# Performance work log

Hardware: AMD Instinct MI355X
Metric: run time of the kernel (lower is better)

The kernel has to match this reference:

```python
"""One inference step of a 4-layer hybrid decoder trunk (Hymba-style parallel head groups).

Each layer: sandwich-normed mixer sub-layer, then sandwich-normed SwiGLU FFN.
The mixer splits the mixing width (= D_MODEL) into two parallel head groups fed by ONE
combined input projection of the same pre-normed input:
  * sliding-window GQA (16 q heads, 4 kv heads, head_dim 64, window 128) with learned
    per-head attention sinks and a T5 relative-position bias (32 buckets, table shared
    by all layers), computed in banded 128-query blocks;
  * short gated convolution: y = B * conv3(C * h), depthwise causal width-3 conv.
Group outputs are concatenated and sent through ONE output projection.
16 learned meta tokens are prepended to prompt sequences (dropped from y_prompt).

Inputs:
  x_prompt   (BATCH, SEQ, D_MODEL)
  x_sample   (DEC_BATCH, DEC_SEQ, D_MODEL)
  cache_k    (DEPTH, DEC_BATCH, W_BUF, N_KV_HEADS, HEAD_DIM)   W_BUF = min(WINDOW, PAST_LEN)
  cache_v    (DEPTH, DEC_BATCH, W_BUF, N_KV_HEADS, HEAD_DIM)
  state_conv (DEPTH, DEC_BATCH, CONV_WIDTH-1, CONV_DIM)        last conv-input rows
  weights (see setup_inputs)
Outputs (tuple):
  y_prompt        (BATCH, SEQ, D_MODEL)
  y_sample        (DEC_BATCH, DEC_SEQ, D_MODEL)
  k_prompt        (DEPTH, BATCH, WINDOW, N_KV_HEADS, HEAD_DIM)   last WINDOW key rows
  v_prompt        (DEPTH, BATCH, WINDOW, N_KV_HEADS, HEAD_DIM)
  conv_prompt     (DEPTH, BATCH, CONV_WIDTH-1, CONV_DIM)
  k_sample        (DEPTH, DEC_BATCH, W_BUF, N_KV_HEADS, HEAD_DIM) updated window buffer
  v_sample        (DEPTH, DEC_BATCH, W_BUF, N_KV_HEADS, HEAD_DIM)
  conv_sample     (DEPTH, DEC_BATCH, CONV_WIDTH-1, CONV_DIM)
"""
import math
import jax, jax.numpy as jnp
from jax import lax

D_MODEL = 2048
BATCH = 4
SEQ = 2048
DEPTH = 4
DEC_BATCH = 32
DEC_SEQ = 1
PAST_LEN = 16384

HEAD_DIM = 64
ATTN_WIDTH = D_MODEL // 2
N_HEADS = ATTN_WIDTH // HEAD_DIM
N_KV_HEADS = N_HEADS // 4
GROUP = N_HEADS // N_KV_HEADS
Q_DIM = N_HEADS * HEAD_DIM
KV_DIM = N_KV_HEADS * HEAD_DIM
CONV_DIM = D_MODEL - ATTN_WIDTH
CONV_WIDTH = 3
MIX_DIM = Q_DIM + CONV_DIM
IN_DIM = Q_DIM + 2 * KV_DIM + 3 * CONV_DIM
WINDOW = 128
BLOCK = 128
NUM_BUCKETS = 32
MAX_DISTANCE = 128
N_META = 16
D_FF = ((8 * D_MODEL // 3 + 255) // 256) * 256
RMS_EPS = 1e-6
SCALE = HEAD_DIM ** -0.5


def rms_norm(x, g):
    xf = x.astype(jnp.float32)
    y = xf * lax.rsqrt(jnp.mean(xf * xf, axis=-1, keepdims=True) + RMS_EPS)
    return (y * g.astype(jnp.float32)).astype(x.dtype)


def t5_bucket(d):
    max_exact = NUM_BUCKETS // 2
    df = jnp.maximum(d, 1).astype(jnp.float32)
    large = max_exact + (jnp.log(df / max_exact) / math.log(MAX_DISTANCE / max_exact)
                         * (NUM_BUCKETS - max_exact)).astype(jnp.int32)
    large = jnp.minimum(large, NUM_BUCKETS - 1)
    return jnp.where(d < max_exact, d, large)


def rel_bias_lookup(table, d):
    b = table[t5_bucket(jnp.maximum(d, 0))]
    return jnp.transpose(b, (2, 0, 1)).reshape(N_KV_HEADS, GROUP, *d.shape).astype(jnp.float32)


def sink_softmax(s, sink):
    sk = sink.astype(jnp.float32).reshape(N_KV_HEADS, GROUP)[:, :, None, None]
    m = jnp.maximum(jnp.max(s, axis=-1, keepdims=True), sk)
    e = jnp.exp(s - m)
    return e / (jnp.sum(e, axis=-1, keepdims=True) + jnp.exp(sk - m))


def split_proj(z):
    o1 = Q_DIM
    o2 = o1 + KV_DIM
    o3 = o2 + KV_DIM
    o4 = o3 + CONV_DIM
    o5 = o4 + CONV_DIM
    return jnp.split(z, [o1, o2, o3, o4, o5], axis=-1)


def band_pattern(L):
    pad = (-L) % BLOCK
    nb = (L + pad) // BLOCK
    i = jnp.arange(BLOCK)[:, None]
    j = jnp.arange(2 * BLOCK)[None, :]
    d = BLOCK + i - j
    n = jnp.arange(nb)[:, None, None]
    k_abs = (n - 1) * BLOCK + j
    mask = (d >= 0) & (d <= WINDOW) & (k_abs >= pad)
    return d, mask


def swa_prompt(q, k, v, sink, bias, mask):
    B, L = q.shape[:2]
    pad = (-L) % BLOCK
    nb = (L + pad) // BLOCK
    qp = (jnp.pad(q, ((0, 0), (pad, 0), (0, 0))) * SCALE).reshape(
        B, nb, BLOCK, N_KV_HEADS, GROUP, HEAD_DIM)

    def band(t):
        tp = jnp.pad(t, ((0, 0), (pad, 0), (0, 0))).reshape(B, nb, BLOCK, N_KV_HEADS, HEAD_DIM)
        prev = jnp.pad(tp[:, :-1], ((0, 0), (1, 0), (0, 0), (0, 0), (0, 0)))
        return jnp.concatenate([prev, tp], axis=2)

    kk, vv = band(k), band(v)
    s = jnp.einsum('bnqkgd,bnskd->bnkgqs', qp, kk).astype(jnp.float32) + bias
    s = jnp.where(mask[None, :, None, None], s, -jnp.inf)
    p = sink_softmax(s, sink).astype(v.dtype)
    o = jnp.einsum('bnkgqs,bnskd->bnqkgd', p, vv).reshape(B, nb * BLOCK, Q_DIM)
    return o[:, pad:]


def swa_sample(q, k, v, kbuf, vbuf, sink, table):
    DB, T = q.shape[:2]
    WB = kbuf.shape[1]
    qs = (q * SCALE).reshape(DB, T, N_KV_HEADS, GROUP, HEAD_DIM)
    kk = jnp.concatenate([kbuf.astype(k.dtype), k.reshape(DB, T, N_KV_HEADS, HEAD_DIM)], axis=1)
    vv = jnp.concatenate([vbuf.astype(v.dtype), v.reshape(DB, T, N_KV_HEADS, HEAD_DIM)], axis=1)
    d = (WB + jnp.arange(T))[:, None] - jnp.arange(WB + T)[None, :]
    mask = (d >= 0) & (d <= WINDOW)
    s = jnp.einsum('btkgd,bskd->bkgts', qs, kk).astype(jnp.float32) + rel_bias_lookup(table, d)
    s = jnp.where(mask, s, -jnp.inf)
    p = sink_softmax(s, sink).astype(v.dtype)
    o = jnp.einsum('bkgts,bskd->btkgd', p, vv).reshape(DB, T, Q_DIM)
    return o, kk[:, -WB:], vv[:, -WB:]


def causal_conv(u_ext, w, T):
    return sum(w[i] * u_ext[:, i:i + T] for i in range(CONV_WIDTH))


def swiglu(x, wg, wu, wd):
    return (jax.nn.silu(x @ wg) * (x @ wu)) @ wd


def setup_inputs(seed: int = 0) -> dict:
    key = jax.random.key(seed)
    ks = jax.random.split(key, 20)
    W_BUF = min(WINDOW, PAST_LEN)
    nrm = jax.random.normal
    return {
        "x_prompt": nrm(ks[0], (BATCH, SEQ, D_MODEL), jnp.float32),
        "x_sample": nrm(ks[1], (DEC_BATCH, DEC_SEQ, D_MODEL), jnp.float32),
        "cache_k": nrm(ks[2], (DEPTH, DEC_BATCH, W_BUF, N_KV_HEADS, HEAD_DIM), jnp.float32),
        "cache_v": nrm(ks[3], (DEPTH, DEC_BATCH, W_BUF, N_KV_HEADS, HEAD_DIM), jnp.float32),
        "state_conv": nrm(ks[4], (DEPTH, DEC_BATCH, CONV_WIDTH - 1, CONV_DIM), jnp.float32),
        "meta_tokens": nrm(ks[5], (N_META, D_MODEL), jnp.float32),
        "rel_bias": 0.5 * nrm(ks[6], (NUM_BUCKETS, N_HEADS), jnp.float32),
        "w_in": nrm(ks[7], (DEPTH, D_MODEL, IN_DIM), jnp.float32) * D_MODEL ** -0.5,
        "conv_w": nrm(ks[8], (DEPTH, CONV_WIDTH, CONV_DIM), jnp.float32) * CONV_WIDTH ** -0.5,
        "attn_sinks": nrm(ks[9], (DEPTH, N_HEADS), jnp.float32),
        "w_out": nrm(ks[10], (DEPTH, MIX_DIM, D_MODEL), jnp.float32) * MIX_DIM ** -0.5,
        "norm_pre_mix": 1.0 + 0.05 * nrm(ks[11], (DEPTH, D_MODEL), jnp.float32),
        "norm_post_mix": 1.0 + 0.05 * nrm(ks[12], (DEPTH, D_MODEL), jnp.float32),
        "norm_pre_ffn": 1.0 + 0.05 * nrm(ks[13], (DEPTH, D_MODEL), jnp.float32),
        "norm_post_ffn": 1.0 + 0.05 * nrm(ks[14], (DEPTH, D_MODEL), jnp.float32),
        "w_gate": nrm(ks[15], (DEPTH, D_MODEL, D_FF), jnp.float32) * D_MODEL ** -0.5,
        "w_up": nrm(ks[16], (DEPTH, D_MODEL, D_FF), jnp.float32) * D_MODEL ** -0.5,
        "w_down": nrm(ks[17], (DEPTH, D_FF, D_MODEL), jnp.float32) * D_FF ** -0.5,
    }


def reference(x_prompt, x_sample, cache_k, cache_v, state_conv, meta_tokens, rel_bias,
              w_in, conv_w, attn_sinks, w_out, norm_pre_mix, norm_post_mix,
              norm_pre_ffn, norm_post_ffn, w_gate, w_up, w_down):
    B = x_prompt.shape[0]
    meta = jnp.broadcast_to(meta_tokens[None].astype(x_prompt.dtype), (B, N_META, D_MODEL))
    hp = jnp.concatenate([meta, x_prompt], axis=1)
    hs = x_sample
    L = hp.shape[1]
    T = hs.shape[1]
    d_band, mask_band = band_pattern(L)
    bias_band = rel_bias_lookup(rel_bias, d_band)

    kp_l, vp_l, cp_l, ks_l, vs_l, cs_l = [], [], [], [], [], []
    for l in range(DEPTH):
        xn = rms_norm(hp, norm_pre_mix[l])
        q, k, v, gb, gc, hc = split_proj(xn @ w_in[l])
        a = swa_prompt(q, k, v, attn_sinks[l], bias_band, mask_band)
        u = gc * hc
        u_ext = jnp.pad(u, ((0, 0), (CONV_WIDTH - 1, 0), (0, 0)))
        c = gb * causal_conv(u_ext, conv_w[l], L)
        mix = jnp.concatenate([a, c], axis=-1) @ w_out[l]
        hp = hp + rms_norm(mix, norm_post_mix[l])
        kp_l.append(k.reshape(B, L, N_KV_HEADS, HEAD_DIM)[:, -WINDOW:])
        vp_l.append(v.reshape(B, L, N_KV_HEADS, HEAD_DIM)[:, -WINDOW:])
        cp_l.append(u[:, -(CONV_WIDTH - 1):])
        hp = hp + rms_norm(swiglu(rms_norm(hp, norm_pre_ffn[l]), w_gate[l], w_up[l], w_down[l]),
                           norm_post_ffn[l])

        xn = rms_norm(hs, norm_pre_mix[l])
        q, k, v, gb, gc, hc = split_proj(xn @ w_in[l])
        a, kb_new, vb_new = swa_sample(q, k, v, cache_k[l], cache_v[l], attn_sinks[l], rel_bias)
        u = gc * hc
        u_ext = jnp.concatenate([state_conv[l].astype(u.dtype), u], axis=1)
        c = gb * causal_conv(u_ext, conv_w[l], T)
        mix = jnp.concatenate([a, c], axis=-1) @ w_out[l]
        hs = hs + rms_norm(mix, norm_post_mix[l])
        ks_l.append(kb_new)
        vs_l.append(vb_new)
        cs_l.append(u_ext[:, -(CONV_WIDTH - 1):])
        hs = hs + rms_norm(swiglu(rms_norm(hs, norm_pre_ffn[l]), w_gate[l], w_up[l], w_down[l]),
                           norm_post_ffn[l])

    y_prompt = hp[:, N_META:]
    y_sample = hs
    k_prompt = jnp.stack(kp_l)
    v_prompt = jnp.stack(vp_l)
    conv_prompt = jnp.stack(cp_l)
    k_sample = jnp.stack(ks_l)
    v_sample = jnp.stack(vs_l)
    conv_sample = jnp.stack(cs_l)
    return (y_prompt, y_sample, k_prompt, v_prompt, conv_prompt, k_sample, v_sample, conv_sample)
```

## Files before the change

kernel.hip:

```cpp
#include <hip/hip_runtime.h>
#include <hip/hip_cooperative_groups.h>
#include <cstdio>
#include <cstdint>
namespace cg = cooperative_groups;
#define REP_PRO 1
#define REP_MIX 1
#define REP_GIN 1
#define REP_GOUT 1
#define REP_GGU 1
#define REP_GDN 1
#define EXTRA_SYNC 0
#define GSYNC() do { xcd_barrier(xb); for (int e_ = 0; e_ < EXTRA_SYNC; ++e_) xcd_barrier(xb); } while (0)

#define LAS __attribute__((address_space(3)))
typedef unsigned short bf16_t;
typedef short bf16x8 __attribute__((ext_vector_type(8)));
typedef float f32x4 __attribute__((ext_vector_type(4)));
typedef float f32x2 __attribute__((ext_vector_type(2)));
typedef unsigned u32x4 __attribute__((ext_vector_type(4)));
typedef unsigned u32x2 __attribute__((ext_vector_type(2)));

constexpr int D = 2048, NBATCH = 4, SEQ = 2048, NMETA = 16, LSEQ = SEQ + NMETA, DEPTH = 4, DB = 32, WIN = 128;
constexpr int MPROMPT = NBATCH * LSEQ;
constexpr int MREAL = MPROMPT + DB;
constexpr int MP = 8448;
constexpr int INDIM = 4608, DFF = 5632, NGU = 2 * DFF, CDIM = 1024;
constexpr int ZQ = 0, ZK = 1024, ZV = 1280, ZGB = 1536, ZGC = 2560, ZHC = 3584;
constexpr float RMS_EPS = 1e-6f;
constexpr int NHEADS = 16;

constexpr size_t O_YP = 0, O_YS = 16777216, O_KP = 16842752, O_VP = 17367040, O_CP = 17891328, O_KS = 17924096, O_VS = 22118400, O_CS = 26312704;

constexpr size_t SZ_WIN = (size_t)INDIM * D * 2, SZ_WOUT = (size_t)D * D * 2, SZ_WGU = (size_t)NGU * D * 2, SZ_WDN = (size_t)D * DFF * 2;
constexpr size_t WS_WIN = 0;
constexpr size_t WS_WOUT = WS_WIN + DEPTH * SZ_WIN;
constexpr size_t WS_WGU = WS_WOUT + DEPTH * SZ_WOUT;
constexpr size_t WS_WDN = WS_WGU + DEPTH * SZ_WGU;
constexpr size_t WS_ZACT = WS_WDN + DEPTH * SZ_WDN;
constexpr size_t WS_MIXIN = WS_ZACT + (size_t)MP * DFF * 2;
constexpr size_t WS_MIXB = WS_MIXIN + (size_t)MP * D * 2;
constexpr size_t WS_MIXB1 = WS_MIXB + (size_t)MP * D * 2;
constexpr size_t WS_H = WS_MIXB1 + (size_t)MP * D * 2;
constexpr size_t WS_HB = WS_H + (size_t)MP * D * 4;
constexpr size_t WS_RS = WS_HB + (size_t)MP * D * 2;
constexpr size_t WS_BAR = WS_RS + (size_t)MP * 4;
constexpr size_t WS_END = WS_BAR + 16384;

constexpr int RING_BYTES = 131072, BIAS_OFF = RING_BYTES, LDS_BYTES = 147456;
constexpr int BIAS_STRIDE = 132;
constexpr int MISC_OFF = BIAS_OFF + NHEADS * BIAS_STRIDE * 4;

__device__ __forceinline__ unsigned cvt_pk_bf16(float lo, float hi) { unsigned r; asm volatile("v_cvt_pk_bf16_f32 %0, %1, %2" : "=v"(r) : "v"(lo), "v"(hi)); return r; }
__device__ __forceinline__ float bf_lo(unsigned u) { return __uint_as_float(u << 16); }
__device__ __forceinline__ float bf_hi(unsigned u) { return __uint_as_float(u & 0xffff0000u); }
__device__ __forceinline__ float wave_sum(float v) {
#pragma unroll
    for (int o = 1; o < 64; o <<= 1) v += __shfl_xor(v, o);
    return v;
}
__device__ __forceinline__ float wave_max(float v) {
#pragma unroll
    for (int o = 1; o < 64; o <<= 1) v = fmaxf(v, __shfl_xor(v, o));
    return v;
}
#define LDS_WAIT() asm volatile("s_waitcnt lgkmcnt(0)" ::: "memory")


#define XB_TMO      128
#define XB_XCNT(j)  (256  + 64 * (j))
#define XB_XSUB(j)  (1280 + 64 * (j))
#define XB_XGEN(j)  (2304 + 64 * (j))
#define XB_TOP      3328
#define XB_TOPGEN   3392
#define XCD_BAR_WORDS 3456
#define XB_SPIN_CAP (1u << 18)
__device__ __forceinline__ unsigned xb_ld(unsigned* p)              { return __hip_atomic_load(p, __ATOMIC_RELAXED, __HIP_MEMORY_SCOPE_AGENT); }
__device__ __forceinline__ unsigned xb_add(unsigned* p, unsigned v) { return __hip_atomic_fetch_add(p, v, __ATOMIC_RELAXED, __HIP_MEMORY_SCOPE_AGENT); }
__device__ __forceinline__ unsigned xb_xcc_id() { return (unsigned)__builtin_amdgcn_s_getreg((3 << 11) | 20) & 0xFu; }
#define XB_SPIN(cond, bar) do { unsigned _sp = 0; while (cond) { __builtin_amdgcn_s_sleep(1); \
    if ((++_sp & 255u) == 0u) { if (xb_ld(&(bar)[XB_TMO])) break; if (_sp > XB_SPIN_CAP) { atomicAdd(&(bar)[XB_TMO], 1u); break; } } } } while (0)
struct XcdBarrier { unsigned* bar; unsigned x; volatile LAS unsigned* st; };
__device__ __forceinline__ XcdBarrier xcd_barrier_post(unsigned* bar, volatile LAS unsigned* st) {
    XcdBarrier b; b.bar = bar; b.x = xb_xcc_id(); b.st = st;
    if (threadIdx.x == 0) (void)xb_add(&bar[XB_XCNT(b.x)], 1u);
    return b;
}
__device__ __forceinline__ void xcd_barrier_complete(unsigned* bar, unsigned x, unsigned& nloc, unsigned& nx) {
    const unsigned G = gridDim.x * gridDim.y * gridDim.z;
    unsigned sum, cnt, mine, sp = 0u;
    for (;;) {
        sum = 0u; cnt = 0u; mine = 0u;
#pragma unroll
        for (unsigned j = 0; j < 16; ++j) { const unsigned c = xb_ld(&bar[XB_XCNT(j)]); sum += c; cnt += (c > 0u) ? 1u : 0u; mine = (j == x) ? c : mine; }
        if (sum == G) break;
        __builtin_amdgcn_s_sleep(1);
        if ((++sp & 255u) == 0u) { if (xb_ld(&bar[XB_TMO])) break; if (sp > XB_SPIN_CAP) { atomicAdd(&bar[XB_TMO], 1u); break; } }
    }
    nloc = mine > 0u ? mine : 1u; nx = cnt > 0u ? cnt : 1u;
}
__device__ __forceinline__ void xcd_barrier(const XcdBarrier& b) {
    asm volatile("s_waitcnt vmcnt(0)" ::: "memory");
    __syncthreads();
    if (threadIdx.x == 0) {
        unsigned* bar = b.bar;
        __builtin_amdgcn_s_waitcnt(0);
        unsigned nloc = b.st[0], nx = b.st[1];
        if (nloc == 0u) { xcd_barrier_complete(bar, b.x, nloc, nx); b.st[0] = nloc; b.st[1] = nx; }
        const unsigned old = xb_add(&bar[XB_XSUB(b.x)], 1u);
        const unsigned gen = old / nloc;
        if (old + 1u == (gen + 1u) * nloc) {
            __builtin_amdgcn_fence(__ATOMIC_RELEASE, "agent");
            asm volatile("s_waitcnt vmcnt(0)" ::: "memory");
            const unsigned og = xb_add(&bar[XB_TOP], 1u);
            const unsigned tg = og / nx;
            if (og + 1u == (tg + 1u) * nx) xb_add(&bar[XB_TOPGEN], 1u);
            else XB_SPIN(xb_ld(&bar[XB_TOPGEN]) == tg, bar);
            __builtin_amdgcn_fence(__ATOMIC_ACQUIRE, "agent");
            xb_add(&bar[XB_XGEN(b.x)], 1u);
            asm volatile("s_waitcnt vmcnt(0)" ::: "memory");
        } else {
            XB_SPIN(xb_ld(&bar[XB_XGEN(b.x)]) == gen, bar);
            __builtin_amdgcn_fence(__ATOMIC_ACQUIRE, "agent");
            asm volatile("s_waitcnt vmcnt(0)" ::: "memory");
        }
    }
    __syncthreads();
// ... 112 lines not shown
                for (int n = 0; n < 2; ++n) acc[a][b][m][n] = (f32x4){0.f, 0.f, 0.f, 0.f};
    bf16x8 At[4][2], B0[2][2], B1[2][2];
    const char* cA = (const char*)g.A + (size_t)cur.pm * tstep + (size_t)cur.kt0 * kstep; const char* cB = (const char*)g.Bt + (size_t)cur.pn * tstep + (size_t)cur.kt0 * kstep;
    PG8_STAGE(PG8_SB(0, 0), cB, voffB); PG8_STAGE(PG8_SB(0, 1), cB + hstep, voffB); PG8_STAGE(PG8_SA(0, 0), cA, voffA); PG8_STAGE(PG8_SA(0, 1), cA + hstep, voffA);
    if (wr == 1) PG8_BAR;
    PG8_WAIT_V(2); PG8_BAR;
    PG8_STAGE(PG8_SB(1, 0), cB + kstep, voffB); PG8_STAGE(PG8_SA(1, 0), cA + kstep, voffA); PG8_STAGE(PG8_SB(1, 1), cB + hstep + kstep, voffB);
    PG8_WAIT_V(6); PG8_BAR;
    for (;;) {
        const bool has_next = S.next(ui + 1, nxt);
        const char* nA = has_next ? (const char*)g.A + (size_t)nxt.pm * tstep + (size_t)nxt.kt0 * kstep : cA; const char* nB = has_next ? (const char*)g.Bt + (size_t)nxt.pn * tstep + (size_t)nxt.kt0 * kstep : cB;
        const int nt = cur.len;
        for (int t = 0; t < nt; t += 2) {
            const bool last = (t == nt - 2);
            const char* a1 = cA + (size_t)(t + 1) * kstep;
            const char* a2 = last ? nA : cA + (size_t)(t + 2) * kstep; const char* b2 = last ? nB : cB + (size_t)(t + 2) * kstep;
            const char* a3 = a2 + kstep; const char* b3 = b2 + kstep;
            PG8_LDB(B0, 0, 0); PG8_LDB(B1, 0, 1); PG8_SCHED; PG8_LDA(At, 0, 0); PG8_STAGE(PG8_SA(1, 1), a1 + hstep, voffA);
            PG8_WAIT_V(8); PG8_WAIT_L(0); PG8_BAR; PG8_MMA(0, 0, At, B0); PG8_MMA(0, 1, At, B1); PG8_BAR; PG8_SCHED;
            PG8_LDA(At, 0, 1); PG8_STAGE(PG8_SB(0, 0), b2, voffB); PG8_STAGE(PG8_SB(0, 1), b2 + hstep, voffB); PG8_STAGE(PG8_SA(0, 0), a2, voffA);
            PG8_WAIT_V(8); PG8_WAIT_L(0); PG8_BAR; PG8_MMA(1, 0, At, B0); PG8_MMA(1, 1, At, B1); PG8_BAR; PG8_SCHED;
            PG8_LDB(B0, 1, 0); PG8_LDB(B1, 1, 1); PG8_SCHED; PG8_LDA(At, 1, 0); PG8_STAGE(PG8_SA(0, 1), a2 + hstep, voffA);
            PG8_WAIT_V(8); PG8_WAIT_L(0); PG8_BAR; PG8_MMA(0, 0, At, B0); PG8_MMA(0, 1, At, B1); PG8_BAR; PG8_SCHED;
            PG8_LDA(At, 1, 1); PG8_STAGE(PG8_SB(1, 0), b3, voffB); PG8_STAGE(PG8_SB(1, 1), b3 + hstep, voffB); PG8_STAGE(PG8_SA(1, 0), a3, voffA);
            PG8_WAIT_V(8); PG8_WAIT_L(0); PG8_BAR; PG8_MMA(1, 0, At, B0); PG8_MMA(1, 1, At, B1); PG8_BAR; PG8_SCHED;
        }
        if (wr == 0) PG8_BAR;
        E(acc, cur, wr, wc, fr, fq);
        if (!has_next) break;
#pragma unroll
        for (int a = 0; a < 2; ++a)
#pragma unroll
            for (int b = 0; b < 2; ++b)
#pragma unroll
                for (int m = 0; m < 4; ++m)
#pragma unroll
                    for (int n = 0; n < 2; ++n) acc[a][b][m][n] = (f32x4){0.f, 0.f, 0.f, 0.f};
        cur = nxt; cA = nA; cB = nB; ++ui;
        if (wr == 1) PG8_BAR;
    }
    PG8_WAIT_V(0);
    PG8_BAR;
#undef PG8_SA
#undef PG8_SB
#undef PG8_STAGE
#undef PG8_LDA
#undef PG8_LDB
#undef PG8_MMA
#undef PG8_WAIT_V
#undef PG8_WAIT_L
#undef PG8_BAR
#undef PG8_SCHED
}
}

struct Params {
    const float *x_prompt, *x_sample, *cache_k, *cache_v, *state_conv, *meta, *rel_bias, *w_in, *conv_w, *sinks, *w_out,
        *n_pre_mix, *n_post_mix, *n_pre_ffn, *n_post_ffn, *w_gate, *w_up, *w_down;
    float* out; unsigned char* ws;
};

__device__ __forceinline__ void transpose_item(const float* __restrict__ W, int K, int N, bf16_t* WT, const float* __restrict__ gain, int mode, LAS unsigned* scr, int item, int lane) {
    const int nblk = N / 64, kb = item / nblk, nb = item % nblk, k0 = 64 * kb, n0 = 64 * nb;
    const int c4 = lane & 15, kq = lane >> 4;
    f32x4 v0[8], v1[8];
#pragma unroll
    for (int i = 0; i < 8; ++i) { const int kp = kq + 4 * i; const float* s = W + (size_t)(k0 + 2 * kp) * N + n0 + 4 * c4; v0[i] = *(const f32x4*)s; v1[i] = *(const f32x4*)(s + N); }
#pragma unroll
    for (int i = 0; i < 8; ++i) { const int kp = kq + 4 * i;
        float g0 = 1.f, g1 = 1.f; if (gain) { g0 = gain[k0 + 2 * kp]; g1 = gain[k0 + 2 * kp + 1]; }
        LAS unsigned* d = scr + (4 * c4) * 33 + kp;
        d[0] = cvt_pk_bf16(v0[i].x * g0, v1[i].x * g1); d[33] = cvt_pk_bf16(v0[i].y * g0, v1[i].y * g1); d[66] = cvt_pk_bf16(v0[i].z * g0, v1[i].z * g1); d[99] = cvt_pk_bf16(v0[i].w * g0, v1[i].w * g1); }
    LDS_WAIT(); __builtin_amdgcn_wave_barrier(); asm volatile("" ::: "memory");
    int rbase = n0;
    if (mode) rbase = ((n0 >> 7) << 8) + (n0 & 127) + (mode == 2 ? 128 : 0);
    const int kc = lane & 7;
#pragma unroll
    for (int j = 0; j < 8; ++j) { const int n = (lane >> 3) + 8 * j; const LAS unsigned* s = scr + n * 33 + 4 * kc;
        u32x4 o; o.x = s[0]; o.y = s[1]; o.z = s[2]; o.w = s[3];
        *(u32x4*)(WT + (size_t)(rbase + n) * K + k0 + 8 * kc) = o; }
    LDS_WAIT(); __builtin_amdgcn_wave_barrier(); asm volatile("" ::: "memory");
}

__device__ __forceinline__ void prologue(const Params& p, LAS unsigned char* lds, int wid, int lane) {
    LAS unsigned* scr = (LAS unsigned*)(lds + wid * 16384);
    const int gw = blockIdx.x * 8 + wid, NGW = gridDim.x * 8;
    constexpr int I_IN = (D / 64) * (INDIM / 64), I_OUT = (D / 64) * (D / 64), I_G = (D / 64) * (DFF / 64), I_DN = (DFF / 64) * (D / 64);
    constexpr int I_LAYER = I_IN + I_OUT + 2 * I_G + I_DN;
    bf16_t* win = (bf16_t*)(p.ws + WS_WIN); bf16_t* wout = (bf16_t*)(p.ws + WS_WOUT); bf16_t* wgu = (bf16_t*)(p.ws + WS_WGU); bf16_t* wdn = (bf16_t*)(p.ws + WS_WDN);
    for (int it = gw; it < DEPTH * I_LAYER; it += NGW) {
        const int l = it / I_LAYER; int r = it % I_LAYER;
        if (r < I_IN) { transpose_item(p.w_in + (size_t)l * D * INDIM, D, INDIM, win + (size_t)l * INDIM * D, p.n_pre_mix + l * D, 0, scr, r, lane); continue; } r -= I_IN;
        if (r < I_OUT) { transpose_item(p.w_out + (size_t)l * D * D, D, D, wout + (size_t)l * D * D, nullptr, 0, scr, r, lane); continue; } r -= I_OUT;
        if (r < I_G) { transpose_item(p.w_gate + (size_t)l * D * DFF, D, DFF, wgu + (size_t)l * NGU * D, p.n_pre_ffn + l * D, 1, scr, r, lane); continue; } r -= I_G;
        if (r < I_G) { transpose_item(p.w_up + (size_t)l * D * DFF, D, DFF, wgu + (size_t)l * NGU * D, p.n_pre_ffn + l * D, 2, scr, r, lane); continue; } r -= I_G;
        transpose_item(p.w_down + (size_t)l * DFF * D, DFF, D, wdn + (size_t)l * D * DFF, nullptr, 0, scr, r, lane);
    }
    float* H = (float*)(p.ws + WS_H); bf16_t* HB = (bf16_t*)(p.ws + WS_HB); float* RS = (float*)(p.ws + WS_RS);
    for (int m = gw; m < MREAL; m += NGW) {
        const float* src;
        if (m < MPROMPT) { const int b = m / LSEQ, t = m % LSEQ; src = t < NMETA ? p.meta + (size_t)t * D : p.x_prompt + ((size_t)b * SEQ + (t - NMETA)) * D; }
        else src = p.x_sample + (size_t)(m - MPROMPT) * D;
        const f32x4* xr = (const f32x4*)src + lane; f32x4* hr = (f32x4*)(H + (size_t)m * D) + lane; u32x2* hb = (u32x2*)(HB + (size_t)m * D) + lane;
        float ss = 0.f;
#pragma unroll
        for (int j = 0; j < 8; ++j) { const f32x4 v = xr[64 * j]; ss += (v.x * v.x + v.y * v.y) + (v.z * v.z + v.w * v.w); hr[64 * j] = v; u32x2 w; w.x = cvt_pk_bf16(v.x, v.y); w.y = cvt_pk_bf16(v.z, v.w); hb[64 * j] = w; }
        ss = wave_sum(ss);
        if (lane == 0) RS[m] = 1.f / sqrtf(ss * (1.f / D) + RMS_EPS);
    }
}

template <int PP> __device__ __forceinline__ void postnorm(const Params& p, const float* __restrict__ g, bool last, int wid, int lane) {
    const int gw = blockIdx.x * 8 + wid, NGW = gridDim.x * 8;
    float* H = (float*)(p.ws + WS_H); bf16_t* HB = (bf16_t*)(p.ws + WS_HB); float* RS = (float*)(p.ws + WS_RS); const bf16_t* MIXB = (const bf16_t*)(p.ws + WS_MIXB); const bf16_t* MIXB1 = (const bf16_t*)(p.ws + WS_MIXB1);
    for (int m = gw; m < MREAL; m += NGW) {
        const u32x2* mr = (const u32x2*)(MIXB + (size_t)m * D) + lane; const u32x2* mr1 = (const u32x2*)(MIXB1 + (size_t)m * D) + lane;
        f32x4* hr = (f32x4*)(H + (size_t)m * D) + lane; u32x2* hb = (u32x2*)(HB + (size_t)m * D) + lane; const f32x4* gr = (const f32x4*)g + lane;
        const int tile0 = (m >> 8) * 8;
        u32x2 w0[8], w1[8]; f32x4 hv[8], gv[8];
#pragma unroll
        for (int j = 0; j < 8; ++j) { w0[j] = mr[64 * j]; w1[j] = mr1[64 * j]; }
#pragma unroll
        for (int j = 0; j < 8; ++j) { hv[j] = hr[64 * j]; gv[j] = gr[64 * j]; }
        f32x4 mv[8]; float ss = 0.f;
#pragma unroll
        for (int j = 0; j < 8; ++j) { mv[j] = (f32x4){bf_lo(w0[j].x), bf_hi(w0[j].x), bf_lo(w0[j].y), bf_hi(w0[j].y)};
            if (pg8::StreamKOrder<PP>::is_split(tile0 + j, (int)gridDim.x)) mv[j] += (f32x4){bf_lo(w1[j].x), bf_hi(w1[j].x), bf_lo(w1[j].y), bf_hi(w1[j].y)};
            ss += (mv[j].x * mv[j].x + mv[j].y * mv[j].y) + (mv[j].z * mv[j].z + mv[j].w * mv[j].w); }
        ss = wave_sum(ss);
        const float r = 1.f / sqrtf(ss * (1.f / D) + RMS_EPS);
        float* yrow = nullptr;
        if (last) { if (m < MPROMPT) { const int b = m / LSEQ, t = m % LSEQ; if (t >= NMETA) yrow = p.out + O_YP + ((size_t)b * SEQ + (t - NMETA)) * D; } else yrow = p.out + O_YS + (size_t)(m - MPROMPT) * D; }
        float s2 = 0.f;
#pragma unroll
        for (int j = 0; j < 8; ++j) {
            const f32x4 hn = hv[j] + mv[j] * r * gv[j];
            s2 += (hn.x * hn.x + hn.y * hn.y) + (hn.z * hn.z + hn.w * hn.w);
            hr[64 * j] = hn; u32x2 w; w.x = cvt_pk_bf16(hn.x, hn.y); w.y = cvt_pk_bf16(hn.z, hn.w); hb[64 * j] = w;
            if (yrow) ((f32x4*)yrow)[lane + 64 * j] = hn;
        }
        s2 = wave_sum(s2);
        if (lane == 0) RS[m] = 1.f / sqrtf(s2 * (1.f / D) + RMS_EPS);
    }
}

constexpr int AT_KR = 208, AT_KS = 72, AT_VS = 216, AT_PS = 168;
constexpr int AT_K_OFF = 0, AT_V_OFF = AT_KR * AT_KS * 2  , AT_P_OFF = AT_V_OFF + 64 * AT_VS * 2  , AT_P_WAVE = 16 * AT_PS * 2  ;

__device__ __forceinline__ void attn_prompt_unit(LAS unsigned char* lds, int b, int kvh, int qt, const bf16_t* __restrict__ z, bf16_t* mixin, const float* __restrict__ sinks, int tid, int wid, int lane) {
    LAS bf16_t* Ks = (LAS bf16_t*)(lds + AT_K_OFF);
    LAS bf16_t* Vt = (LAS bf16_t*)(lds + AT_V_OFF);
    LAS bf16_t* Pw = (LAS bf16_t*)(lds + AT_P_OFF + wid * AT_P_WAVE);
    const LAS float* biasL = (const LAS float*)(lds + BIAS_OFF);
    const int q0 = qt * 64, rowb = b * LSEQ;
    for (int c = tid; c < AT_KR * 8; c += 512) {
        const int kr = c >> 3, ch = c & 7; int t = q0 - 144 + kr; t = t < 0 ? 0 : (t > LSEQ - 1 ? LSEQ - 1 : t);
        const bf16_t* src = z + (size_t)(rowb + t) * INDIM + kvh * 64 + ch * 8;
        const u32x4 kv = *(const u32x4*)(src + ZK);
        const u32x4 vv = *(const u32x4*)(src + ZV);
        *(LAS u32x4*)(Ks + kr * AT_KS + ch * 8) = kv;
        LAS bf16_t* vd = Vt + (ch * 8) * AT_VS + kr;
        vd[0 * AT_VS] = (bf16_t)(vv.x & 0xffffu); vd[1 * AT_VS] = (bf16_t)(vv.x >> 16);
        vd[2 * AT_VS] = (bf16_t)(vv.y & 0xffffu); vd[3 * AT_VS] = (bf16_t)(vv.y >> 16);
        vd[4 * AT_VS] = (bf16_t)(vv.z & 0xffffu); vd[5 * AT_VS] = (bf16_t)(vv.z >> 16);
        vd[6 * AT_VS] = (bf16_t)(vv.w & 0xffffu); vd[7 * AT_VS] = (bf16_t)(vv.w >> 16);
    }
    __syncthreads();
    const int h = kvh * 4 + (wid & 3), i16 = lane & 15, g = lane >> 4;
    const float sink = sinks[h];
#pragma unroll 1
    for (int tile = 0; tile < 2; ++tile) {
        const int tq0 = q0 + (wid >> 2) * 32 + tile * 16;
        if (tq0 >= LSEQ) continue;
        const int koff = tq0 - q0;
        const int t = tq0 + i16; const int tq = t > LSEQ - 1 ? LSEQ - 1 : t;
        const bf16_t* qp = z + (size_t)(rowb + tq) * INDIM + ZQ + h * 64 + 8 * g;
        const bf16x8 qf0 = *(const bf16x8*)qp, qf1 = *(const bf16x8*)(qp + 32);
        f32x4 s[10];
#pragma unroll
        for (int nt = 0; nt < 10; ++nt) {
            const LAS bf16_t* kp = Ks + (koff + nt * 16 + i16) * AT_KS + 8 * g;
            const bf16x8 k0 = *(const LAS bf16x8*)kp, k1 = *(const LAS bf16x8*)(kp + 32);
            f32x4 a = (f32x4){0.f, 0.f, 0.f, 0.f};
            a = __builtin_amdgcn_mfma_f32_16x16x32_bf16(k0, qf0, a, 0, 0, 0);
            a = __builtin_amdgcn_mfma_f32_16x16x32_bf16(k1, qf1, a, 0, 0, 0);
            s[nt] = a;
        }
        float mx = sink;
#pragma unroll
        for (int nt = 0; nt < 10; ++nt)
#pragma unroll
            for (int r = 0; r < 4; ++r) {
                const int kk = nt * 16 + 4 * g + r; const int dist = 144 + i16 - kk; const int tk = tq0 - 144 + kk;
                const bool ok = dist >= 0 && dist <= WIN && tk >= 0;
                const int dc = dist < 0 ? 0 : (dist > WIN ? WIN : dist);
                const float v = ok ? s[nt][r] * 0.125f + biasL[h * BIAS_STRIDE + dc] : -INFINITY;
                s[nt][r] = v; mx = fmaxf(mx, v);
            }
        mx = fmaxf(mx, __shfl_xor(mx, 16)); mx = fmaxf(mx, __shfl_xor(mx, 32));
        float sum = 0.f;
#pragma unroll
        for (int nt = 0; nt < 10; ++nt) {
            const float e0 = __expf(s[nt][0] - mx), e1 = __expf(s[nt][1] - mx), e2 = __expf(s[nt][2] - mx), e3 = __expf(s[nt][3] - mx);
            sum += (e0 + e1) + (e2 + e3);
            u32x2 w; w.x = cvt_pk_bf16(e0, e1); w.y = cvt_pk_bf16(e2, e3);
            *(LAS u32x2*)(Pw + i16 * AT_PS + nt * 16 + 4 * g) = w;
        }
        sum += __shfl_xor(sum, 16); sum += __shfl_xor(sum, 32);
        const float inv = 1.f / (sum + __expf(sink - mx));
        LDS_WAIT(); __builtin_amdgcn_wave_barrier();
        f32x4 o[4];
#pragma unroll
        for (int dn = 0; dn < 4; ++dn) o[dn] = (f32x4){0.f, 0.f, 0.f, 0.f};
#pragma unroll
        for (int ks = 0; ks < 5; ++ks) {
            const bf16x8 pf = *(const LAS bf16x8*)(Pw + i16 * AT_PS + ks * 32 + 8 * g);
#pragma unroll
            for (int dn = 0; dn < 4; ++dn) {
                const bf16x8 vf = *(const LAS bf16x8*)(Vt + (dn * 16 + i16) * AT_VS + koff + ks * 32 + 8 * g);
                o[dn] = __builtin_amdgcn_mfma_f32_16x16x32_bf16(vf, pf, o[dn], 0, 0, 0);
            }
// ... 82 lines not shown
        }
        const f32x4 w0a = *(const f32x4*)(cw + c0), w0b = *(const f32x4*)(cw + c0 + 4), w1a = *(const f32x4*)(cw + CDIM + c0), w1b = *(const f32x4*)(cw + CDIM + c0 + 4),
                    w2a = *(const f32x4*)(cw + 2 * CDIM + c0), w2b = *(const f32x4*)(cw + 2 * CDIM + c0 + 4);
        const float w0[8] = {w0a.x, w0a.y, w0a.z, w0a.w, w0b.x, w0b.y, w0b.z, w0b.w}, w1[8] = {w1a.x, w1a.y, w1a.z, w1a.w, w1b.x, w1b.y, w1b.z, w1b.w},
                    w2[8] = {w2a.x, w2a.y, w2a.z, w2a.w, w2b.x, w2b.y, w2b.z, w2b.w};
        float r[8];
#pragma unroll
        for (int i = 0; i < 8; ++i) r[i] = gb[i] * (w0[i] * u2[i] + w1[i] * u1[i] + w2[i] * u0[i]);
        u32x4 w; w.x = cvt_pk_bf16(r[0], r[1]); w.y = cvt_pk_bf16(r[2], r[3]); w.z = cvt_pk_bf16(r[4], r[5]); w.w = cvt_pk_bf16(r[6], r[7]);
        *(u32x4*)(mixin + (size_t)m * D + 1024 + c0) = w;
    }
}

__device__ __forceinline__ void kv_prompt_row(int l, int idx, const Params& p, const bf16_t* __restrict__ z, int lane) {
    const int b = idx >> 7, w = idx & 127;
    const bf16_t* zr = z + (size_t)(b * LSEQ + (LSEQ - WIN) + w) * INDIM;
    const u32x2 kv = *(const u32x2*)(zr + ZK + 4 * lane), vv = *(const u32x2*)(zr + ZV + 4 * lane);
    const size_t o = (((size_t)l * NBATCH + b) * WIN + w) * 256 + 4 * lane;
    *(f32x4*)(p.out + O_KP + o) = (f32x4){bf_lo(kv.x), bf_hi(kv.x), bf_lo(kv.y), bf_hi(kv.y)};
    *(f32x4*)(p.out + O_VP + o) = (f32x4){bf_lo(vv.x), bf_hi(vv.x), bf_lo(vv.y), bf_hi(vv.y)};
}
__device__ __forceinline__ void kv_sample_row(int l, int idx, const Params& p, const bf16_t* __restrict__ z, int lane) {
    const int b = idx >> 7, w = idx & 127;
    const size_t o = (((size_t)l * DB + b) * WIN + w) * 256 + 4 * lane;
    f32x4 kq, vq;
    if (w < WIN - 1) { kq = *(const f32x4*)(p.cache_k + o + 256); vq = *(const f32x4*)(p.cache_v + o + 256); }
    else { const bf16_t* zr = z + (size_t)(MPROMPT + b) * INDIM; const u32x2 kv = *(const u32x2*)(zr + ZK + 4 * lane), vv = *(const u32x2*)(zr + ZV + 4 * lane);
        kq = (f32x4){bf_lo(kv.x), bf_hi(kv.x), bf_lo(kv.y), bf_hi(kv.y)}; vq = (f32x4){bf_lo(vv.x), bf_hi(vv.x), bf_lo(vv.y), bf_hi(vv.y)}; }
    *(f32x4*)(p.out + O_KS + o) = kq; *(f32x4*)(p.out + O_VS + o) = vq;
}

constexpr int NU_ATT = NBATCH * 4 * 33;
constexpr int NU_SATT = DB * 2;
constexpr int NU_CONV = (MREAL + 63) / 64;
constexpr int NU_KVP = NBATCH * WIN / 64;
constexpr int NU_KVS = DB * WIN / 64;
constexpr int NU_B = NU_ATT + NU_SATT + NU_CONV + NU_KVP + NU_KVS;

__device__ __forceinline__ void mixer_phase(const Params& p, int l, LAS unsigned char* lds, int tid, int wid, int lane) {
    const bf16_t* z = (const bf16_t*)(p.ws + WS_ZACT); bf16_t* mixin = (bf16_t*)(p.ws + WS_MIXIN);
    for (int u = blockIdx.x; u < NU_B; u += gridDim.x) {
        int r = u;
        if (r < NU_ATT) { const int qt = r % 33, bk = r / 33; attn_prompt_unit(lds, bk >> 2, bk & 3, qt, z, mixin, p.sinks + l * NHEADS, tid, wid, lane); continue; } r -= NU_ATT;
        if (r < NU_SATT) { attn_sample_wave(lds, l, r >> 1, (r & 1) * 8 + wid, p, z, mixin, wid, lane); continue; } r -= NU_SATT;
        if (r < NU_CONV) { for (int i = 0; i < 8; ++i) { const int m = r * 64 + wid * 8 + i; if (m < MREAL) conv_row(l, m, p, z, mixin, lane); } continue; } r -= NU_CONV;
        if (r < NU_KVP) { for (int i = 0; i < 8; ++i) kv_prompt_row(l, r * 64 + wid * 8 + i, p, z, lane); continue; } r -= NU_KVP;
        for (int i = 0; i < 8; ++i) kv_sample_row(l, r * 64 + wid * 8 + i, p, z, lane);
    }
}

__global__ void __launch_bounds__(512, 2) hymba_fwd(Params p) {
    extern __shared__ __attribute__((aligned(16))) unsigned char lds_raw[];
    LAS unsigned char* lds = (LAS unsigned char*)lds_raw;
    cg::grid_group grid = cg::this_grid();
    const int tid = threadIdx.x, lane = tid & 63, wid = __builtin_amdgcn_readfirstlane(tid >> 6);

    unsigned* barw = (unsigned*)(p.ws + WS_BAR);
    volatile LAS unsigned* xst = (volatile LAS unsigned*)(lds + MISC_OFF);
    if (blockIdx.x == 0) for (int i = tid; i < XCD_BAR_WORDS; i += 512) __hip_atomic_store(barw + i, 0u, __ATOMIC_RELAXED, __HIP_MEMORY_SCOPE_AGENT);
    if (tid < 2) xst[tid] = 0u;
    {
        LAS float* biasL = (LAS float*)(lds + BIAS_OFF);
        for (int i = tid; i < NHEADS * 129; i += 512) {
            const int h = i / 129, d = i % 129;
            int bkt;
            if (d < 16) bkt = d;
            else { const float df = (float)d; bkt = 16 + (int)(logf(df / 16.f) / logf(8.f) * 16.f); bkt = bkt > 31 ? 31 : bkt; }
            biasL[h * BIAS_STRIDE + d] = p.rel_bias[bkt * NHEADS + h];
        }
    }
    for (int rep = 0; rep < REP_PRO; ++rep) prologue(p, lds, wid, lane);
    grid.sync();
    const XcdBarrier xb = xcd_barrier_post(barw, xst);

    bf16_t* ZACT = (bf16_t*)(p.ws + WS_ZACT); bf16_t* MIXIN = (bf16_t*)(p.ws + WS_MIXIN); bf16_t* MIXB = (bf16_t*)(p.ws + WS_MIXB); bf16_t* MIXB1 = (bf16_t*)(p.ws + WS_MIXB1);
    const int vcu = (gridDim.x % 8 == 0) ? (int)((blockIdx.x % 8) * (gridDim.x / 8) + blockIdx.x / 8) : (int)blockIdx.x;
    const bf16_t* HB = (const bf16_t*)(p.ws + WS_HB); const float* RS = (const float*)(p.ws + WS_RS);
#pragma unroll 1
    for (int l = 0; l < DEPTH; ++l) {
        {
            pg8::Gemm g{HB, (const bf16_t*)(p.ws + WS_WIN + l * SZ_WIN), MP, INDIM, D}; pg8::Epi<0> E{ZACT, INDIM, RS, ZACT};
            pg8::StaticOrder S; S.init(MP, INDIM, D, (int)gridDim.x, (int)blockIdx.x);
            for (int rep = 0; rep < REP_GIN; ++rep) pg8::gemm_phase<D, pg8::Epi<0>, pg8::StaticOrder>(lds, g, S, E);
        }
        GSYNC();
#ifndef NO_MIX
        for (int rep = 0; rep < REP_MIX; ++rep) { int t2 = threadIdx.x; asm volatile("" : "+v"(t2)); mixer_phase(p, l, lds, t2, __builtin_amdgcn_readfirstlane(t2 >> 6), t2 & 63); }
#endif
        GSYNC();
        {
            pg8::Gemm g{MIXIN, (const bf16_t*)(p.ws + WS_WOUT + l * SZ_WOUT), MP, D, D}; pg8::Epi<0> E{MIXB, D, nullptr, MIXB1};
            pg8::StreamKOrder<D / 128> S; S.init((int)gridDim.x, vcu);
            for (int rep = 0; rep < REP_GOUT; ++rep) pg8::gemm_phase<D, pg8::Epi<0>, pg8::StreamKOrder<D / 128>>(lds, g, S, E);
        }
        GSYNC();
        { int t2 = threadIdx.x; asm volatile("" : "+v"(t2)); postnorm<D / 128>(p, p.n_post_mix + l * D, false, __builtin_amdgcn_readfirstlane(t2 >> 6), t2 & 63); }
        GSYNC();
        {
            pg8::Gemm g{HB, (const bf16_t*)(p.ws + WS_WGU + l * SZ_WGU), MP, NGU, D}; pg8::Epi<1> E{ZACT, DFF, RS, ZACT};
            pg8::StaticOrder S; S.init(MP, NGU, D, (int)gridDim.x, (int)blockIdx.x);
            for (int rep = 0; rep < REP_GGU; ++rep) pg8::gemm_phase<D, pg8::Epi<1>, pg8::StaticOrder>(lds, g, S, E);
        }
        GSYNC();
        {
            pg8::Gemm g{ZACT, (const bf16_t*)(p.ws + WS_WDN + l * SZ_WDN), MP, D, DFF}; pg8::Epi<0> E{MIXB, D, nullptr, MIXB1};
            pg8::StreamKOrder<DFF / 128> S; S.init((int)gridDim.x, vcu);
            for (int rep = 0; rep < REP_GDN; ++rep) pg8::gemm_phase<DFF, pg8::Epi<0>, pg8::StreamKOrder<DFF / 128>>(lds, g, S, E);
        }
        GSYNC();
        { int t2 = threadIdx.x; asm volatile("" : "+v"(t2)); postnorm<DFF / 128>(p, p.n_post_ffn + l * D, l == DEPTH - 1, __builtin_amdgcn_readfirstlane(t2 >> 6), t2 & 63); }
        if (l != DEPTH - 1) GSYNC();
    }
}

extern "C" void kernel_launch(void* const* d_in, const int* in_sizes, int n_in, void* d_out, int out_size, void* d_ws, size_t ws_size, hipStream_t stream) {
    static int grid_blocks = 0;
    if (grid_blocks == 0) {
        if (n_in != 18 || ws_size < WS_END) { fprintf(stderr, "kernel_launch: unexpected inputs (n_in %d, ws %zu, need %zu)\n", n_in, ws_size, (size_t)WS_END); grid_blocks = -1; return; }
        int dev = 0, cus = 0, per_cu = 0;
        hipGetDevice(&dev);
        hipDeviceGetAttribute(&cus, hipDeviceAttributeMultiprocessorCount, dev);
        hipFuncSetAttribute((const void*)hymba_fwd, hipFuncAttributeMaxDynamicSharedMemorySize, LDS_BYTES);
        hipOccupancyMaxActiveBlocksPerMultiprocessor(&per_cu, (const void*)hymba_fwd, 512, LDS_BYTES);
        if (per_cu < 1) per_cu = 1;
        grid_blocks = cus * per_cu;
    }
    if (grid_blocks < 0) return;
    Params p{};
    const float** pp = (const float**)&p;
    for (int i = 0; i < 18; ++i) pp[i] = (const float*)d_in[i];
    p.out = (float*)d_out; p.ws = (unsigned char*)d_ws;
    void* args[] = {&p};
    hipError_t e = hipLaunchCooperativeKernel((const void*)hymba_fwd, dim3(grid_blocks), dim3(512), args, LDS_BYTES, stream);
    if (e != hipSuccess) fprintf(stderr, "cooperative launch failed: %s (grid %d)\n", hipGetErrorString(e), grid_blocks);
}
```

Before: 3.809 ms.

## Overlap next-layer weight conversion with GEMM tail idle blocks; drop fp32 residual

Converts only layer 0 weights in the prologue. Later layers' weight transpose/convert work is split across the tail of the input-projection and gate/up GEMM phases, and goes to blocks left idle by the tile-count remainder. Separately, the fp32 residual buffer H is removed and the residual stream is kept only in bf16 (HB). This cuts postnorm memory traffic and the prologue's serial work, at the cost of precision loss from accumulating the residual in bf16.

```diff
diff --git a/kernel.hip b/kernel.hip
--- a/kernel.hip
+++ b/kernel.hip
@@ -40,8 +40,7 @@
 constexpr size_t WS_MIXIN = WS_ZACT + (size_t)MP * DFF * 2;
 constexpr size_t WS_MIXB = WS_MIXIN + (size_t)MP * D * 2;
 constexpr size_t WS_MIXB1 = WS_MIXB + (size_t)MP * D * 2;
-constexpr size_t WS_H = WS_MIXB1 + (size_t)MP * D * 2;
-constexpr size_t WS_HB = WS_H + (size_t)MP * D * 4;
+constexpr size_t WS_HB = WS_MIXB1 + (size_t)MP * D * 2;
 constexpr size_t WS_RS = WS_HB + (size_t)MP * D * 2;
 constexpr size_t WS_BAR = WS_RS + (size_t)MP * 4;
 constexpr size_t WS_END = WS_BAR + 16384;
@@ -320,29 +319,40 @@
     LDS_WAIT(); __builtin_amdgcn_wave_barrier(); asm volatile("" ::: "memory");
 }
 
+constexpr int I_IN = (D / 64) * (INDIM / 64), I_OUT = (D / 64) * (D / 64), I_G = (D / 64) * (DFF / 64), I_DN = (DFF / 64) * (D / 64);
+constexpr int I_LAYER = I_IN + I_OUT + 2 * I_G + I_DN;
+constexpr int I_SPLIT = (I_LAYER * 5 / 8) & ~7;
+__device__ __forceinline__ void convert_items(const Params& p, int l, int it0, int it1, int worker, int nw, LAS unsigned char* lds, int wid, int lane) {
+    LAS unsigned* scr = (LAS unsigned*)(lds + wid * 16384);
+    bf16_t* win = (bf16_t*)(p.ws + WS_WIN) + (size_t)l * INDIM * D; bf16_t* wout = (bf16_t*)(p.ws + WS_WOUT) + (size_t)l * D * D;
+    bf16_t* wgu = (bf16_t*)(p.ws + WS_WGU) + (size_t)l * NGU * D; bf16_t* wdn = (bf16_t*)(p.ws + WS_WDN) + (size_t)l * D * DFF;
+    for (int it = it0 + worker; it < it1; it += nw) {
+        int r = it;
+        if (r < I_IN) { transpose_item(p.w_in + (size_t)l * D * INDIM, D, INDIM, win, p.n_pre_mix + l * D, 0, scr, r, lane); continue; } r -= I_IN;
+        if (r < I_OUT) { transpose_item(p.w_out + (size_t)l * D * D, D, D, wout, nullptr, 0, scr, r, lane); continue; } r -= I_OUT;
+        if (r < I_G) { transpose_item(p.w_gate + (size_t)l * D * DFF, D, DFF, wgu, p.n_pre_ffn + l * D, 1, scr, r, lane); continue; } r -= I_G;
+        if (r < I_G) { transpose_item(p.w_up + (size_t)l * D * DFF, D, DFF, wgu, p.n_pre_ffn + l * D, 2, scr, r, lane); continue; } r -= I_G;
+        transpose_item(p.w_down + (size_t)l * DFF * D, DFF, D, wdn, nullptr, 0, scr, r, lane);
+    }
+}
+__device__ __forceinline__ void filler(const Params& p, int l, int it0, int it1, int nwg, LAS unsigned char* lds, int wid, int lane) {
+    const int G = gridDim.x, r = nwg % G, c = blockIdx.x;
+    if (r == 0) convert_items(p, l, it0, it1, c * 8 + wid, G * 8, lds, wid, lane);
+    else if (c >= r) convert_items(p, l, it0, it1, (c - r) * 8 + wid, (G - r) * 8, lds, wid, lane);
+}
+
 __device__ __forceinline__ void prologue(const Params& p, LAS unsigned char* lds, int wid, int lane) {
-    LAS unsigned* scr = (LAS unsigned*)(lds + wid * 16384);
     const int gw = blockIdx.x * 8 + wid, NGW = gridDim.x * 8;
-    constexpr int I_IN = (D / 64) * (INDIM / 64), I_OUT = (D / 64) * (D / 64), I_G = (D / 64) * (DFF / 64), I_DN = (DFF / 64) * (D / 64);
-    constexpr int I_LAYER = I_IN + I_OUT + 2 * I_G + I_DN;
-    bf16_t* win = (bf16_t*)(p.ws + WS_WIN); bf16_t* wout = (bf16_t*)(p.ws + WS_WOUT); bf16_t* wgu = (bf16_t*)(p.ws + WS_WGU); bf16_t* wdn = (bf16_t*)(p.ws + WS_WDN);
-    for (int it = gw; it < DEPTH * I_LAYER; it += NGW) {
-        const int l = it / I_LAYER; int r = it % I_LAYER;
-        if (r < I_IN) { transpose_item(p.w_in + (size_t)l * D * INDIM, D, INDIM, win + (size_t)l * INDIM * D, p.n_pre_mix + l * D, 0, scr, r, lane); continue; } r -= I_IN;
-        if (r < I_OUT) { transpose_item(p.w_out + (size_t)l * D * D, D, D, wout + (size_t)l * D * D, nullptr, 0, scr, r, lane); continue; } r -= I_OUT;
-        if (r < I_G) { transpose_item(p.w_gate + (size_t)l * D * DFF, D, DFF, wgu + (size_t)l * NGU * D, p.n_pre_ffn + l * D, 1, scr, r, lane); continue; } r -= I_G;
-        if (r < I_G) { transpose_item(p.w_up + (size_t)l * D * DFF, D, DFF, wgu + (size_t)l * NGU * D, p.n_pre_ffn + l * D, 2, scr, r, lane); continue; } r -= I_G;
-        transpose_item(p.w_down + (size_t)l * DFF * D, DFF, D, wdn + (size_t)l * D * DFF, nullptr, 0, scr, r, lane);
-    }
-    float* H = (float*)(p.ws + WS_H); bf16_t* HB = (bf16_t*)(p.ws + WS_HB); float* RS = (float*)(p.ws + WS_RS);
+    convert_items(p, 0, 0, I_LAYER, gw, NGW, lds, wid, lane);
+    bf16_t* HB = (bf16_t*)(p.ws + WS_HB); float* RS = (float*)(p.ws + WS_RS);
     for (int m = gw; m < MREAL; m += NGW) {
         const float* src;
         if (m < MPROMPT) { const int b = m / LSEQ, t = m % LSEQ; src = t < NMETA ? p.meta + (size_t)t * D : p.x_prompt + ((size_t)b * SEQ + (t - NMETA)) * D; }
         else src = p.x_sample + (size_t)(m - MPROMPT) * D;
-        const f32x4* xr = (const f32x4*)src + lane; f32x4* hr = (f32x4*)(H + (size_t)m * D) + lane; u32x2* hb = (u32x2*)(HB + (size_t)m * D) + lane;
+        const f32x4* xr = (const f32x4*)src + lane; u32x2* hb = (u32x2*)(HB + (size_t)m * D) + lane;
         float ss = 0.f;
 #pragma unroll
-        for (int j = 0; j < 8; ++j) { const f32x4 v = xr[64 * j]; ss += (v.x * v.x + v.y * v.y) + (v.z * v.z + v.w * v.w); hr[64 * j] = v; u32x2 w; w.x = cvt_pk_bf16(v.x, v.y); w.y = cvt_pk_bf16(v.z, v.w); hb[64 * j] = w; }
+        for (int j = 0; j < 8; ++j) { const f32x4 v = xr[64 * j]; ss += (v.x * v.x + v.y * v.y) + (v.z * v.z + v.w * v.w); u32x2 w; w.x = cvt_pk_bf16(v.x, v.y); w.y = cvt_pk_bf16(v.z, v.w); hb[64 * j] = w; }
         ss = wave_sum(ss);
         if (lane == 0) RS[m] = 1.f / sqrtf(ss * (1.f / D) + RMS_EPS);
     }
@@ -350,16 +360,16 @@
 
 template <int PP> __device__ __forceinline__ void postnorm(const Params& p, const float* __restrict__ g, bool last, int wid, int lane) {
     const int gw = blockIdx.x * 8 + wid, NGW = gridDim.x * 8;
-    float* H = (float*)(p.ws + WS_H); bf16_t* HB = (bf16_t*)(p.ws + WS_HB); float* RS = (float*)(p.ws + WS_RS); const bf16_t* MIXB = (const bf16_t*)(p.ws + WS_MIXB); const bf16_t* MIXB1 = (const bf16_t*)(p.ws + WS_MIXB1);
+    bf16_t* HB = (bf16_t*)(p.ws + WS_HB); float* RS = (float*)(p.ws + WS_RS); const bf16_t* MIXB = (const bf16_t*)(p.ws + WS_MIXB); const bf16_t* MIXB1 = (const bf16_t*)(p.ws + WS_MIXB1);
     for (int m = gw; m < MREAL; m += NGW) {
         const u32x2* mr = (const u32x2*)(MIXB + (size_t)m * D) + lane; const u32x2* mr1 = (const u32x2*)(MIXB1 + (size_t)m * D) + lane;
-        f32x4* hr = (f32x4*)(H + (size_t)m * D) + lane; u32x2* hb = (u32x2*)(HB + (size_t)m * D) + lane; const f32x4* gr = (const f32x4*)g + lane;
+        u32x2* hb = (u32x2*)(HB + (size_t)m * D) + lane; const f32x4* gr = (const f32x4*)g + lane;
         const int tile0 = (m >> 8) * 8;
-        u32x2 w0[8], w1[8]; f32x4 hv[8], gv[8];
-#pragma unroll
-        for (int j = 0; j < 8; ++j) { w0[j] = mr[64 * j]; w1[j] = mr1[64 * j]; }
-#pragma unroll
-        for (int j = 0; j < 8; ++j) { hv[j] = hr[64 * j]; gv[j] = gr[64 * j]; }
+        u32x2 w0[8], w1[8], hw[8]; f32x4 gv[8];
+#pragma unroll
+        for (int j = 0; j < 8; ++j) { w0[j] = mr[64 * j]; w1[j] = mr1[64 * j]; hw[j] = hb[64 * j]; }
+#pragma unroll
+        for (int j = 0; j < 8; ++j) gv[j] = gr[64 * j];
         f32x4 mv[8]; float ss = 0.f;
 #pragma unroll
         for (int j = 0; j < 8; ++j) { mv[j] = (f32x4){bf_lo(w0[j].x), bf_hi(w0[j].x), bf_lo(w0[j].y), bf_hi(w0[j].y)};
@@ -372,9 +382,10 @@
         float s2 = 0.f;
 #pragma unroll
         for (int j = 0; j < 8; ++j) {
-            const f32x4 hn = hv[j] + mv[j] * r * gv[j];
+            const f32x4 hv = (f32x4){bf_lo(hw[j].x), bf_hi(hw[j].x), bf_lo(hw[j].y), bf_hi(hw[j].y)};
+            const f32x4 hn = hv + mv[j] * r * gv[j];
             s2 += (hn.x * hn.x + hn.y * hn.y) + (hn.z * hn.z + hn.w * hn.w);
-            hr[64 * j] = hn; u32x2 w; w.x = cvt_pk_bf16(hn.x, hn.y); w.y = cvt_pk_bf16(hn.z, hn.w); hb[64 * j] = w;
+            u32x2 w; w.x = cvt_pk_bf16(hn.x, hn.y); w.y = cvt_pk_bf16(hn.z, hn.w); hb[64 * j] = w;
             if (yrow) ((f32x4*)yrow)[lane + 64 * j] = hn;
         }
         s2 = wave_sum(s2);
@@ -623,6 +634,7 @@
             pg8::Gemm g{HB, (const bf16_t*)(p.ws + WS_WIN + l * SZ_WIN), MP, INDIM, D}; pg8::Epi<0> E{ZACT, INDIM, RS, ZACT};
             pg8::StaticOrder S; S.init(MP, INDIM, D, (int)gridDim.x, (int)blockIdx.x);
             for (int rep = 0; rep < REP_GIN; ++rep) pg8::gemm_phase<D, pg8::Epi<0>, pg8::StaticOrder>(lds, g, S, E);
+            if (l + 1 < DEPTH) { int t2 = threadIdx.x; asm volatile("" : "+v"(t2)); filler(p, l + 1, 0, I_SPLIT, (MP / 256) * (INDIM / 256), lds, __builtin_amdgcn_readfirstlane(t2 >> 6), t2 & 63); }
         }
         GSYNC();
 #ifndef NO_MIX
@@ -641,6 +653,7 @@
             pg8::Gemm g{HB, (const bf16_t*)(p.ws + WS_WGU + l * SZ_WGU), MP, NGU, D}; pg8::Epi<1> E{ZACT, DFF, RS, ZACT};
             pg8::StaticOrder S; S.init(MP, NGU, D, (int)gridDim.x, (int)blockIdx.x);
             for (int rep = 0; rep < REP_GGU; ++rep) pg8::gemm_phase<D, pg8::Epi<1>, pg8::StaticOrder>(lds, g, S, E);
+            if (l + 1 < DEPTH) { int t2 = threadIdx.x; asm volatile("" : "+v"(t2)); filler(p, l + 1, I_SPLIT, I_LAYER, (MP / 256) * (NGU / 256), lds, __builtin_amdgcn_readfirstlane(t2 >> 6), t2 & 63); }
         }
         GSYNC();
         {
```

New measurement: 3.636 ms. -4.5%, faster.
